# Kernel optimization log

Hardware: AMD Instinct MI355X
Metric: run time of the kernel (lower is better)

The kernel has to match this reference:

```python
"""Hybrid decoder block with parallel head groups (Hymba-style integration).

Each layer: sandwich-normalised single mixer sub-layer whose mixing width is split
into two head groups fed by ONE combined input projection:
  group A: chunked causal gMLP spatial gating (8 heads x 128 ch, chunks of 128 positions)
  group B: Griffin RG-LRU (width-4 causal depthwise conv + real-gated linear recurrence,
           8 block-diagonal gate blocks of 128 ch)
Each branch is multiplied by its own SiLU gate path (Mamba-block widening), RMS-normalised
per branch (Hymba branch norm / scale), concatenated and sent through ONE output projection.
After the post-norm residual add, a Gemma-3n style per-layer input embedding p[l] is
projected to D_MODEL, gated by sigmoid(W h), and added to the residual.

Inputs:  x (BATCH, SEQ, D_MODEL), p (DEPTH, BATCH, SEQ, 256), per-layer weights stacked on DEPTH.
Output:  (BATCH, SEQ, D_MODEL).
"""
import jax, jax.numpy as jnp
from jax import lax

D_MODEL = 2048
BATCH = 4
SEQ = 8192
DEPTH = 1

D_MIX = D_MODEL
D_GMLP = D_MIX // 2
D_LRU = D_MIX - D_GMLP
CHUNK = 128
GMLP_HEAD_DIM = 128
N_GMLP_HEADS = D_GMLP // GMLP_HEAD_DIM
LRU_BLOCK = 128
N_LRU_BLOCKS = D_LRU // LRU_BLOCK
CONV_WIDTH = 4
LRU_C = 8.0
D_PLE = 256
EPS = 1e-6
D_IN_PROJ = 3 * D_GMLP + 2 * D_LRU


def rmsnorm(x, g):
    xf = x.astype(jnp.float32)
    y = xf * lax.rsqrt(jnp.mean(xf * xf, axis=-1, keepdims=True) + EPS)
    return (y * g.astype(jnp.float32)).astype(x.dtype)


def layernorm(x, g, b):
    xf = x.astype(jnp.float32)
    mu = jnp.mean(xf, axis=-1, keepdims=True)
    xc = xf - mu
    y = xc * lax.rsqrt(jnp.mean(xc * xc, axis=-1, keepdims=True) + EPS)
    return (y * g.astype(jnp.float32) + b.astype(jnp.float32)).astype(x.dtype)


def gmlp_branch(u, v, ln_g, ln_b, w_s, b_s):
    bsz, s, _ = v.shape
    u = jax.nn.gelu(u)
    v = layernorm(jax.nn.gelu(v), ln_g, ln_b)
    vc = v.reshape(bsz, s // CHUNK, CHUNK, N_GMLP_HEADS, GMLP_HEAD_DIM)
    causal = jnp.tril(jnp.ones((CHUNK, CHUNK), dtype=bool))
    w = jnp.where(causal[None], w_s, jnp.zeros_like(w_s))
    mixed = jnp.einsum('hts,bcshd->bcthd', w, vc) + jnp.transpose(b_s)[None, None, :, :, None]
    return u * mixed.reshape(bsz, s, D_GMLP)


def _lin_rec_combine(left, right):
    a_l, b_l = left
    a_r, b_r = right
    return a_l * a_r, a_r * b_l + b_r


def rglru_branch(xb, conv_w, conv_b, w_a, b_a, w_x, b_x, lam):
    bsz, s, c = xb.shape
    xc = lax.conv_general_dilated(
        xb, conv_w, window_strides=(1,), padding=[(CONV_WIDTH - 1, 0)],
        dimension_numbers=('NWC', 'WIO', 'NWC'), feature_group_count=c) + conv_b
    xh = xc.reshape(bsz, s, N_LRU_BLOCKS, LRU_BLOCK)
    r = jax.nn.sigmoid(jnp.einsum('bshi,hij->bshj', xh, w_a) + b_a).reshape(bsz, s, c)
    i = jax.nn.sigmoid(jnp.einsum('bshi,hij->bshj', xh, w_x) + b_x).reshape(bsz, s, c)
    log_a = -LRU_C * r.astype(jnp.float32) * jax.nn.softplus(-lam.astype(jnp.float32))
    a = jnp.exp(log_a)
    mult = jnp.sqrt(-jnp.expm1(2.0 * log_a))
    is_first = (jnp.arange(s) == 0)[None, :, None]
    mult = jnp.where(is_first, jnp.ones_like(mult), mult)
    bt = mult * (i * xc).astype(jnp.float32)
    _, h = lax.associative_scan(_lin_rec_combine, (a, bt), axis=1)
    return h.astype(xb.dtype)


def setup_inputs(seed: int = 0) -> dict:
    key = jax.random.key(seed)
    ks = jax.random.split(key, 24)
    f32 = jnp.float32
    n = lambda k, shape, scale: jax.random.normal(k, shape, f32) * scale
    gain = lambda k, shape: 1.0 + 0.01 * jax.random.normal(k, shape, f32)
    x = jax.random.normal(ks[0], (BATCH, SEQ, D_MODEL), f32)
    p = jax.random.normal(ks[1], (DEPTH, BATCH, SEQ, D_PLE), f32)
    pre_g = gain(ks[2], (DEPTH, D_MODEL))
    w_in = n(ks[3], (DEPTH, D_MODEL, D_IN_PROJ), D_MODEL ** -0.5)
    gmlp_ln_g = gain(ks[4], (DEPTH, D_GMLP))
    gmlp_ln_b = n(ks[5], (DEPTH, D_GMLP), 0.01)
    gmlp_ws = n(ks[6], (DEPTH, N_GMLP_HEADS, CHUNK, CHUNK), CHUNK ** -0.5)
    gmlp_bs = gain(ks[7], (DEPTH, N_GMLP_HEADS, CHUNK))
    conv_w = n(ks[8], (DEPTH, CONV_WIDTH, 1, D_LRU), CONV_WIDTH ** -0.5)
    conv_b = n(ks[9], (DEPTH, D_LRU), 0.01)
    w_a = n(ks[10], (DEPTH, N_LRU_BLOCKS, LRU_BLOCK, LRU_BLOCK), LRU_BLOCK ** -0.5)
    b_a = n(ks[11], (DEPTH, N_LRU_BLOCKS, LRU_BLOCK), 0.01)
    w_x = n(ks[12], (DEPTH, N_LRU_BLOCKS, LRU_BLOCK, LRU_BLOCK), LRU_BLOCK ** -0.5)
    b_x = n(ks[13], (DEPTH, N_LRU_BLOCKS, LRU_BLOCK), 0.01)
    a0 = jax.random.uniform(ks[14], (DEPTH, D_LRU), f32, 0.9, 0.999)
    s0 = a0 ** (1.0 / LRU_C)
    lam = jnp.log(s0) - jnp.log1p(-s0)
    gmlp_out_g = gain(ks[15], (DEPTH, D_GMLP))
    lru_out_g = gain(ks[16], (DEPTH, D_LRU))
    w_out = n(ks[17], (DEPTH, D_MIX, D_MODEL), D_MIX ** -0.5)
    post_g = gain(ks[18], (DEPTH, D_MODEL))
    w_pe = n(ks[19], (DEPTH, D_PLE, D_MODEL), D_PLE ** -0.5)
    w_pg = n(ks[20], (DEPTH, D_MODEL, D_MODEL), D_MODEL ** -0.5)
    return {"x": x, "p": p, "pre_g": pre_g, "w_in": w_in, "gmlp_ln_g": gmlp_ln_g,
            "gmlp_ln_b": gmlp_ln_b, "gmlp_ws": gmlp_ws, "gmlp_bs": gmlp_bs,
            "conv_w": conv_w, "conv_b": conv_b, "w_a": w_a, "b_a": b_a, "w_x": w_x,
            "b_x": b_x, "lam": lam, "gmlp_out_g": gmlp_out_g, "lru_out_g": lru_out_g,
            "w_out": w_out, "post_g": post_g, "w_pe": w_pe, "w_pg": w_pg}


def reference(x, p, pre_g, w_in, gmlp_ln_g, gmlp_ln_b, gmlp_ws, gmlp_bs, conv_w, conv_b,
              w_a, b_a, w_x, b_x, lam, gmlp_out_g, lru_out_g, w_out, post_g, w_pe, w_pg):
    h = x
    splits = [D_GMLP, 2 * D_GMLP, 3 * D_GMLP, 3 * D_GMLP + D_LRU]
    for l in range(DEPTH):
        hn = rmsnorm(h, pre_g[l])
        z = hn @ w_in[l]
        u, v, gate_a, xb, gate_b = jnp.split(z, splits, axis=-1)
        ya = gmlp_branch(u, v, gmlp_ln_g[l], gmlp_ln_b[l], gmlp_ws[l], gmlp_bs[l]) * jax.nn.silu(gate_a)
        yb = rglru_branch(xb, conv_w[l], conv_b[l], w_a[l], b_a[l], w_x[l], b_x[l], lam[l]) * jax.nn.silu(gate_b)
        y = jnp.concatenate([rmsnorm(ya, gmlp_out_g[l]), rmsnorm(yb, lru_out_g[l])], axis=-1)
        h = h + rmsnorm(y @ w_out[l], post_g[l])
        h = h + (p[l] @ w_pe[l]) * jax.nn.sigmoid(h @ w_pg[l])
    return h
```

## Files before the change

kernel.hip:

```cpp
#define MK_N_LAUNCHES 8
#include <hip/hip_runtime.h>
#include <hip/hip_cooperative_groups.h>
#include <cstdio>
#include <cstdint>
namespace cg = cooperative_groups;
namespace pg8 {
#define PG8_LAS __attribute__((address_space(3)))
typedef unsigned short bf16_t;
typedef short bf16x8 __attribute__((ext_vector_type(8)));
typedef float f32x4 __attribute__((ext_vector_type(4)));
typedef unsigned u32x4 __attribute__((ext_vector_type(4)));
constexpr int BM = 256, BK = 64, HALF = 128, HTB = HALF * BK * 2  , STAGE_BYTES = 8 * HTB, NXCD = 8, WGM = 8;

__host__ __device__ __forceinline__ int lds_byte(int r, int c) { const int st = (r >> 4) * 2 + (c >> 5), rr = r & 15, cc = c & 31, ob = rr * 64 + cc * 2; return st * 1024 + (ob ^ (((ob >> 9) & 1) << 5)); }
__host__ __device__ __forceinline__ void stage_rc(int b, int& R, int& C) { const int st = b / 1024, sb = b % 1024, swz = sb ^ (((sb >> 9) & 1) << 5); R = (st >> 1) * 16 + swz / 64; C = (st & 1) * 32 + (swz % 64) / 2; }
__host__ __device__ __forceinline__ int perm32(int rho) { const int n = rho >> 4, i = rho & 15; return 8 * (i >> 2) + 4 * n + (i & 3); }

struct Unit { int pm, pn; };
struct Gemm { const bf16_t* A; const bf16_t* Bt; int M, N, K; };

struct StaticOrder {
    int nM, nN, nwg, G, c;
    __host__ __device__ void init(int M, int N, int G_, int c_) { nM = M / BM; nN = N / BM; nwg = nM * nN; G = G_; c = c_; }
    __host__ __device__ bool next(int i, Unit& u) const {
// ... 95 lines not shown
                for (int bj = 0; bj < 2; ++bj)
#pragma unroll
                    for (int n = 0; n < 2; ++n) { const size_t o2 = off + bj * HALF + n * 16;
                        const f32x4 h1 = *(const f32x4*)(out + o2); const u32x2 pw = *(const u32x2*)(pe + o2); const f32x4 a = acc[ai][bj][m][n];
                        f32x4 r;
                        r[0] = h1[0] + __uint_as_float(pw.x << 16) * fast_sigmoid(a[0]);
                        r[1] = h1[1] + __uint_as_float(pw.x & 0xffff0000u) * fast_sigmoid(a[1]);
                        r[2] = h1[2] + __uint_as_float(pw.y << 16) * fast_sigmoid(a[2]);
                        r[3] = h1[3] + __uint_as_float(pw.y & 0xffff0000u) * fast_sigmoid(a[3]);
                        *(f32x4*)(out + o2) = r; }
                asm volatile("" ::: "memory"); }
    }
};

template <class Epi, class Sched, bool ALIGN_EPI = false, bool SP2 = false>
__device__ __forceinline__ void gemm_phase(PG8_LAS unsigned char* lds, const Gemm g, const Sched& S, const Epi& E) {
    const int tid = threadIdx.x, wid = __builtin_amdgcn_readfirstlane(tid >> 6), lane = tid & 63, wr = wid >> 2, wc = wid & 3, fr = lane & 15, fq = lane >> 4;
    const int K = g.K, nt = K / BK;
    unsigned voffA[2], voffB[2];
#pragma unroll
    for (int i = 0; i < 2; ++i) { int R, C; stage_rc(tid * 16 + i * 8192, R, C); const int Rb = Epi::PERM ? ((R & ~31) + perm32(R & 31)) : R;
        voffA[i] = (unsigned)(R * K + C) * 2u; voffB[i] = (unsigned)(Rb * K + C) * 2u; }
    const size_t kstep = (size_t)(BK * 2);
    const size_t hstep = (size_t)HALF * K * 2;
    const size_t tstep = 2 * hstep;
    const unsigned ldsw = (unsigned)wid * 1024u;
    const int aoff = lds_byte(wr * 64 + fr, fq * 8), boff = lds_byte(wc * 32 + fr, fq * 8);
#define PG8_SA(b, h) (((b) * 2 + (h)) * HTB)
#define PG8_SB(b, h) ((4 + (b) * 2 + (h)) * HTB)
#define PG8_STAGE(bufoff, gbase, voff) do { _Pragma("unroll") for (int _i = 0; _i < 2; ++_i) \
        __builtin_amdgcn_global_load_lds((const unsigned*)((const char*)(gbase) + (voff)[_i]), (PG8_LAS unsigned*)(lds + (bufoff) + ldsw + _i * 8192), 16, 0, 0); } while (0)
#define PG8_LDA(dst, b, h) do { _Pragma("unroll") for (int m = 0; m < 4; ++m) _Pragma("unroll") for (int k = 0; k < 2; ++k) dst[m][k] = *(const PG8_LAS bf16x8*)(lds + PG8_SA(b, h) + aoff + m * 2048 + k * 1024); } while (0)
// ... 140 lines not shown
typedef unsigned u32x4 __attribute__((ext_vector_type(4)));
typedef unsigned u32x2 __attribute__((ext_vector_type(2)));
typedef short bf16x8 __attribute__((ext_vector_type(8)));

__device__ __forceinline__ unsigned f2bf(float f) { unsigned u = __builtin_bit_cast(unsigned, f); return (u + 0x7fffu + ((u >> 16) & 1u)) >> 16; }
__device__ __forceinline__ unsigned pk2(float lo, float hi) { return f2bf(lo) | (f2bf(hi) << 16); }
__device__ __forceinline__ float bflo(unsigned w) { return __uint_as_float(w << 16); }
__device__ __forceinline__ float bfhi(unsigned w) { return __uint_as_float(w & 0xffff0000u); }
__device__ __forceinline__ float wave_sum(float v) {
#pragma unroll
    for (int o = 1; o < 64; o <<= 1) v += __shfl_xor(v, o);
    return v;
}
__device__ __forceinline__ float sigmoidf_(float x) { return __builtin_amdgcn_rcpf(1.0f + __expf(-x)); }

struct Frame {
    LAS uchar* lds;
    int tid, lane, wave, G, bid;
    const float* in[21]; float* out; uchar* ws;
};

__device__ __forceinline__ void p0_transpose_item(const float* W, int K, int N, bf16* WT, LAS float* scr, int item, int lane, const float* ks0, const float* ks1, int ksplit) {
    const int nblk = N / 32, kb = item / nblk, nb = item % nblk, k0 = 64 * kb, n0 = 32 * nb;
#pragma unroll 8
    for (int i = 0; i < 32; ++i) { const int kk = 2 * i + (lane >> 5); float v = W[(size_t)(k0 + kk) * N + n0 + (lane & 31)];
        if (ks0) { const int k = k0 + kk; v *= (k < ksplit) ? ks0[k] : ks1[k - ksplit]; }
        scr[kk * 33 + (lane & 31)] = v; }
    asm volatile("s_waitcnt lgkmcnt(0)" ::: "memory");
    const int c = lane & 7;
#pragma unroll
    for (int j = 0; j < 4; ++j) { const int n = (lane >> 3) + 8 * j; const LAS float* s = scr + (8 * c) * 33 + n;
        u32x4 o; o.x = pk2(s[0 * 33], s[1 * 33]); o.y = pk2(s[2 * 33], s[3 * 33]); o.z = pk2(s[4 * 33], s[5 * 33]); o.w = pk2(s[6 * 33], s[7 * 33]);
        *(u32x4*)(WT + (size_t)(n0 + n) * K + k0 + 8 * c) = o; }
    asm volatile("s_waitcnt lgkmcnt(0)" ::: "memory");
}

__device__ __forceinline__ void p0_prologue(Frame& F) {
    LAS float* scr = (LAS float*)(F.lds + F.wave * 16384);
    const int gw = F.bid * NWAVES + F.wave, NGW = F.G * NWAVES;
    const float* w_in = F.in[3]; const float* w_out = F.in[17]; const float* w_pe = F.in[19]; const float* w_pg = F.in[20];
    const float* w_a = F.in[10]; const float* w_x = F.in[12];
    bf16* WIN = (bf16*)(F.ws + WS_WIN); bf16* WOUT = (bf16*)(F.ws + WS_WOUT); bf16* WPG = (bf16*)(F.ws + WS_WPG); bf16* WPE = (bf16*)(F.ws + WS_WPE);
    bf16* WA = (bf16*)(F.ws + WS_WA); bf16* WX = (bf16*)(F.ws + WS_WX); bf16* WSM = (bf16*)(F.ws + WS_WSM);
    constexpr int I_IN = (DM / 64) * (NZ / 32), I_OUT = (DM / 64) * (DM / 32), I_PG = I_OUT, I_PE = (DP / 64) * (DM / 32), I_SM = 16 * 8;
    constexpr int NITEMS = I_IN + I_OUT + I_PG + I_PE + I_SM;
    for (int it = gw; it < NITEMS; it += NGW) {
        int r = it;
        if (r < I_IN) { p0_transpose_item(w_in, DM, NZ, WIN, scr, r, F.lane, nullptr, nullptr, 0); continue; } r -= I_IN;
        if (r < I_OUT) { p0_transpose_item(w_out, DM, DM, WOUT, scr, r, F.lane, F.in[15], F.in[16], DG); continue; } r -= I_OUT;
        if (r < I_PG) { p0_transpose_item(w_pg, DM, DM, WPG, scr, r, F.lane, nullptr, nullptr, 0); continue; } r -= I_PG;
        if (r < I_PE) { p0_transpose_item(w_pe, DP, DM, WPE, scr, r, F.lane, nullptr, nullptr, 0); continue; } r -= I_PE;
        { const int mat = r >> 3, sub = r & 7;
          const float* src = (mat < 8 ? w_a : w_x) + (size_t)(mat & 7) * 16384; bf16* dst = (mat < 8 ? WA : WX) + (size_t)(mat & 7) * 16384;
          p0_transpose_item(src, 128, 128, dst, scr, sub, F.lane, nullptr, nullptr, 0); }
    }
    { const float* ws_ = F.in[6]; const int gt = F.bid * NTHR + F.tid, NGT = F.G * NTHR;
      for (int i = gt; i < NH * CHK * CHK / 2; i += NGT) { const int e = 2 * i, s = e & 127, t = (e >> 7) & 127; const f32x2 v = *(const f32x2*)(ws_ + e);
          ((unsigned*)WSM)[i] = pk2(s <= t ? v.x : 0.f, (s + 1) <= t ? v.y : 0.f); } }
    { const float* x = F.in[0]; const float* pg = F.in[2]; bf16* A1 = (bf16*)(F.ws + WS_A1);
      for (int m = gw; m < M; m += NGW) {
          const f32x4* xr = (const f32x4*)(x + (size_t)m * DM) + F.lane; f32x4 v[8]; float ss = 0.f;
#pragma unroll
          for (int j = 0; j < 8; ++j) { v[j] = xr[64 * j]; ss += (v[j].x * v[j].x + v[j].y * v[j].y) + (v[j].z * v[j].z + v[j].w * v[j].w); }
          const float rstd = 1.0f / sqrtf(wave_sum(ss) * (1.0f / DM) + EPS);
          u32x2* o8 = (u32x2*)(A1 + (size_t)m * DM) + F.lane;
#pragma unroll
          for (int j = 0; j < 8; ++j) { const f32x4 g = ((const f32x4*)pg)[F.lane + 64 * j];
              u32x2 o; o.x = pk2(v[j].x * rstd * g.x, v[j].y * rstd * g.y); o.y = pk2(v[j].z * rstd * g.z, v[j].w * rstd * g.w); o8[64 * j] = o; }
      } }
    { const float* p = F.in[1]; bf16* PB = (bf16*)(F.ws + WS_PBF); const size_t gt = (size_t)F.bid * NTHR + F.tid, NGT = (size_t)F.G * NTHR;
      for (size_t i = gt; i < (size_t)M * DP / 8; i += NGT) { const f32x4 a = ((const f32x4*)p)[2 * i], b = ((const f32x4*)p)[2 * i + 1];
          u32x4 o; o.x = pk2(a.x, a.y); o.y = pk2(a.z, a.w); o.z = pk2(b.x, b.y); o.w = pk2(b.z, b.w); ((u32x4*)PB)[i] = o; } }
}

__device__ __forceinline__ int sw16(int row) { return (row ^ (row >> 3)) & 15; }
__device__ __forceinline__ int img_off(int row, int chunk) { return row * 256 + ((chunk ^ sw16(row)) << 4); }
__device__ __forceinline__ void load_img(LAS uchar* img, const bf16* src, int tid) {
#pragma unroll
    for (int i = 0; i < 4; ++i) { const int q = tid + NTHR * i, row = q >> 4, ch = q & 15; const u32x4 v = *(const u32x4*)(src + row * 128 + ch * 8); *(LAS u32x4*)(img + img_off(row, ch)) = v; }
}
#define DPP_F(oldv, srcv, ctrl) __builtin_bit_cast(float, __builtin_amdgcn_update_dpp(__builtin_bit_cast(int, (float)(oldv)), __builtin_bit_cast(int, (float)(srcv)), (ctrl), 0xf, 0xf, false))

__device__ __forceinline__ void gmlp_unit(Frame& F, int c, int h) {
    const int tid = F.tid, lane = F.lane, w = F.wave, fr = lane & 15, fq = lane >> 4;
    const int t0 = c * CHK, tg4 = tid >> 4, cg = tid & 15;
    const bf16* Z = (const bf16*)(F.ws + WS_Z); bf16* Y = (bf16*)(F.ws + WS_Y);
    const f32x2* vst = (const f32x2*)(F.ws + WS_VST); float* SSA = (float*)(F.ws + WS_SSA);
    LAS f32x2* stat = (LAS f32x2*)(F.lds + MISC_STAT); LAS float* part = (LAS float*)(F.lds + MISC_PART);
    u32x4 gv[4], uu[4], gg[4];
#pragma unroll
    for (int j = 0; j < 4; ++j) { const bf16* zr = Z + (size_t)(t0 + 4 * tg4 + j) * NZ + 128 * h + 8 * cg;
        uu[j] = *(const u32x4*)zr; gv[j] = *(const u32x4*)(zr + DG); gg[j] = *(const u32x4*)(zr + 2 * DG); }
    if (tid < 128) { const f32x2* vp = vst + (size_t)(t0 + tid) * 16; float s = 0.f, q = 0.f;
#pragma unroll
        for (int k = 0; k < 16; ++k) { const f32x2 v = vp[k]; s += v.x; q += v.y; }
        const float mean = s * (1.0f / DG); float var = q * (1.0f / DG) - mean * mean; var = var > 0.f ? var : 0.f;
        stat[tid] = (f32x2){mean, 1.0f / sqrtf(var + EPS)}; }
    __syncthreads();
    {
        const float* lg = F.in[4] + 128 * h + 8 * cg; const float* lb = F.in[5] + 128 * h + 8 * cg;
        const f32x4 g0 = *(const f32x4*)lg, g1 = *(const f32x4*)(lg + 4), b0 = *(const f32x4*)lb, b1 = *(const f32x4*)(lb + 4);
        const float gsc[8] = {g0.x, g0.y, g0.z, g0.w, g1.x, g1.y, g1.z, g1.w}, bsc[8] = {b0.x, b0.y, b0.z, b0.w, b1.x, b1.y, b1.z, b1.w};
        float nv[4][8];
#pragma unroll
        for (int j = 0; j < 4; ++j) { const f32x2 st = stat[4 * tg4 + j]; const unsigned wv[4] = {gv[j].x, gv[j].y, gv[j].z, gv[j].w};
#pragma unroll
            for (int k = 0; k < 4; ++k) { nv[j][2 * k] = (bflo(wv[k]) - st.x) * st.y * gsc[2 * k] + bsc[2 * k]; nv[j][2 * k + 1] = (bfhi(wv[k]) - st.x) * st.y * gsc[2 * k + 1] + bsc[2 * k + 1]; } }
#pragma unroll
        for (int cc = 0; cc < 8; ++cc) { const int d = 8 * cg + cc; u32x2 o; o.x = pk2(nv[0][cc], nv[1][cc]); o.y = pk2(nv[2][cc], nv[3][cc]);
            *(LAS u32x2*)(F.lds + IMG0 + d * 256 + (((tg4 >> 1) ^ sw16(d)) << 4) + (tg4 & 1) * 8) = o; }
#pragma unroll
        for (int j = 0; j < 4; ++j) { *(LAS u32x4*)(F.lds + IMG2 + img_off(4 * tg4 + j, cg)) = uu[j]; *(LAS u32x4*)(F.lds + IMG3 + img_off(4 * tg4 + j, cg)) = gg[j]; }
    }
    __syncthreads();
    f32x4 acc[8];
#pragma unroll
    for (int T = 0; T < 8; ++T) acc[T] = (f32x4){0.f, 0.f, 0.f, 0.f};
    bf16x8 af[4];
#pragma unroll
    for (int kk = 0; kk < 4; ++kk) af[kk] = *(const LAS bf16x8*)(F.lds + IMG0 + img_off(16 * w + fr, 4 * kk + fq));
#pragma unroll
    for (int T = 0; T < 8; ++T)
#pragma unroll
        for (int kk = 0; kk <= (T >> 1); ++kk) { const bf16x8 bfr = *(const LAS bf16x8*)(F.lds + IMG1 + img_off(16 * T + fr, 4 * kk + fq));
            acc[T] = __builtin_amdgcn_mfma_f32_16x16x32_bf16(af[kk], bfr, acc[T], 0, 0, 0); }
    const float* bs = F.in[7] + h * CHK;
#pragma unroll
    for (int T = 0; T < 8; ++T) { const int t = 16 * T + fr; const float bsv = bs[t];
        const int o = img_off(t, 2 * w + (fq >> 1)) + (fq & 1) * 8;
        const u32x2 uw = *(const LAS u32x2*)(F.lds + IMG2 + o), gw = *(const LAS u32x2*)(F.lds + IMG3 + o);
        const float y0 = bflo(uw.x) * (acc[T][0] + bsv) * bflo(gw.x), y1 = bfhi(uw.x) * (acc[T][1] + bsv) * bfhi(gw.x);
        const float y2 = bflo(uw.y) * (acc[T][2] + bsv) * bflo(gw.y), y3 = bfhi(uw.y) * (acc[T][3] + bsv) * bfhi(gw.y);
        float q = (y0 * y0 + y1 * y1) + (y2 * y2 + y3 * y3);
        u32x2 ow; ow.x = pk2(y0, y1); ow.y = pk2(y2, y3);
        *(u32x2*)(Y + (size_t)(t0 + t) * DM + 128 * h + 16 * w + 4 * fq) = ow;
        q += __shfl_xor(q, 16); q += __shfl_xor(q, 32);
        if (fq == 0) part[w * 128 + t] = q; }
    __syncthreads();
    if (tid < 128) { float s = 0.f;
#pragma unroll
        for (int k = 0; k < 8; ++k) s += part[k * 128 + tid];
        SSA[(size_t)(t0 + tid) * 8 + h] = s; }
}

template <bool APPLY>
__device__ __forceinline__ void lru_unit(Frame& F, int c, int h) {
    const int tid = F.tid, lane = F.lane, w = F.wave, fr = lane & 15, fq = lane >> 4;
    const int t0 = c * CHK, tseq0 = t0 & (SEQ - 1), tg4 = tid >> 4, cg = tid & 15;
    const bf16* Z = (const bf16*)(F.ws + WS_Z); bf16* Y = (bf16*)(F.ws + WS_Y);
    f32x2* AGG = (f32x2*)(F.ws + WS_AGG); float* SSB = (float*)(F.ws + WS_SSB);
    LAS float* part = (LAS float*)(F.lds + MISC_PART); LAS f32x2* cpart = (LAS f32x2*)(F.lds + MISC_CPART);
    u32x4 xb[7], gg[4];
#pragma unroll
    for (int k = 0; k < 7; ++k) { const int trel = 4 * tg4 - 3 + k;
        if (tseq0 + trel >= 0) xb[k] = *(const u32x4*)(Z + (size_t)(t0 + trel) * NZ + 3 * DG + 128 * h + 8 * cg); else xb[k] = (u32x4){0u, 0u, 0u, 0u}; }
    if (APPLY) {
#pragma unroll
        for (int j = 0; j < 4; ++j) gg[j] = *(const u32x4*)(Z + (size_t)(t0 + 4 * tg4 + j) * NZ + 4 * DG + 128 * h + 8 * cg);
        const int ch = tid & 127, pt = tid >> 7, cs = c & 63, cb0 = c - cs; const int lo = 16 * pt, hi = (16 * pt + 16 < cs) ? 16 * pt + 16 : cs;
        float A = 1.f, B = 0.f;
        for (int cc = lo; cc < hi; ++cc) { const f32x2 ab = AGG[(size_t)(cb0 + cc) * DL + 128 * h + ch]; B = ab.x * B + ab.y; A = ab.x * A; }
        cpart[pt * 128 + ch] = (f32x2){A, B};
    }
    {
        const float* cw = F.in[8] + 128 * h + 8 * cg; const float* cbp = F.in[9] + 128 * h + 8 * cg;
        float wk[4][8], cbv[8];
#pragma unroll
        for (int k = 0; k < 4; ++k) { const f32x4 a = *(const f32x4*)(cw + k * DL), b = *(const f32x4*)(cw + k * DL + 4);
            wk[k][0] = a.x; wk[k][1] = a.y; wk[k][2] = a.z; wk[k][3] = a.w; wk[k][4] = b.x; wk[k][5] = b.y; wk[k][6] = b.z; wk[k][7] = b.w; }
        { const f32x4 a = *(const f32x4*)cbp, b = *(const f32x4*)(cbp + 4); cbv[0] = a.x; cbv[1] = a.y; cbv[2] = a.z; cbv[3] = a.w; cbv[4] = b.x; cbv[5] = b.y; cbv[6] = b.z; cbv[7] = b.w; }
        float xc[4][8];
#pragma unroll
        for (int j = 0; j < 4; ++j)
#pragma unroll
            for (int e = 0; e < 8; ++e) xc[j][e] = cbv[e];
#pragma unroll
        for (int k = 0; k < 7; ++k) { const unsigned wv[4] = {xb[k].x, xb[k].y, xb[k].z, xb[k].w};
#pragma unroll
            for (int e2 = 0; e2 < 4; ++e2) { const float lo_ = bflo(wv[e2]), hi_ = bfhi(wv[e2]);
#pragma unroll
// ... 8 lines not shown
#pragma unroll
    for (int T = 0; T < 8; ++T) { accA[T] = (f32x4){0.f, 0.f, 0.f, 0.f}; accX[T] = (f32x4){0.f, 0.f, 0.f, 0.f}; }
    {
        bf16x8 afa[4], afx[4];
#pragma unroll
        for (int kk = 0; kk < 4; ++kk) { afa[kk] = *(const LAS bf16x8*)(F.lds + IMG1 + img_off(16 * w + fr, 4 * kk + fq)); afx[kk] = *(const LAS bf16x8*)(F.lds + IMG2 + img_off(16 * w + fr, 4 * kk + fq)); }
#pragma unroll
        for (int T = 0; T < 8; ++T)
#pragma unroll
            for (int kk = 0; kk < 4; ++kk) { const bf16x8 bfr = *(const LAS bf16x8*)(F.lds + IMG0 + img_off(16 * T + fr, 4 * kk + fq));
                accA[T] = __builtin_amdgcn_mfma_f32_16x16x32_bf16(afa[kk], bfr, accA[T], 0, 0, 0);
                accX[T] = __builtin_amdgcn_mfma_f32_16x16x32_bf16(afx[kk], bfr, accX[T], 0, 0, 0); }
    }
    const int chl = 16 * w + 4 * fq;
    float ba[4], bx[4], sp[4], H[4], Ap[4];
    { const f32x4 a = *(const f32x4*)(F.in[11] + 128 * h + chl), b = *(const f32x4*)(F.in[13] + 128 * h + chl), lm = *(const f32x4*)(F.in[14] + 128 * h + chl);
      ba[0] = a.x; ba[1] = a.y; ba[2] = a.z; ba[3] = a.w; bx[0] = b.x; bx[1] = b.y; bx[2] = b.z; bx[3] = b.w;
      const float lmv[4] = {lm.x, lm.y, lm.z, lm.w};
#pragma unroll
      for (int r = 0; r < 4; ++r) { const float xx = -lmv[r]; sp[r] = (xx > 0.f ? xx : 0.f) + log1pf(__expf(-fabsf(xx))); } }
#pragma unroll
    for (int r = 0; r < 4; ++r) { H[r] = 0.f; Ap[r] = 1.f; }
    if (APPLY) {
#pragma unroll
        for (int r = 0; r < 4; ++r) { float hh = 0.f;
#pragma unroll
            for (int p = 0; p < 4; ++p) { const f32x2 ab = cpart[p * 128 + chl + r]; hh = ab.x * hh + ab.y; }
            H[r] = hh; } }
#pragma unroll
    for (int T = 0; T < 8; ++T) { const int t = 16 * T + fr; const bool first = (tseq0 + t) == 0;
        const int o = img_off(t, 2 * w + (fq >> 1)) + (fq & 1) * 8;
// ... 25 lines not shown
            *(u32x2*)(Y + (size_t)(t0 + t) * DM + DG + 128 * h + chl) = ow;
            q += __shfl_xor(q, 16); q += __shfl_xor(q, 32);
            if (fq == 0) part[w * 128 + t] = q;
        }
    }
    if (!APPLY) { if (fr == 0) {
#pragma unroll
        for (int r = 0; r < 4; ++r) AGG[(size_t)c * DL + 128 * h + chl + r] = (f32x2){Ap[r], H[r]}; } }
    __syncthreads();
    if (APPLY) { if (tid < 128) { float s = 0.f;
#pragma unroll
        for (int k = 0; k < 8; ++k) s += part[k * 128 + tid];
        SSB[(size_t)(t0 + tid) * 8 + h] = s; } }
}

struct Args { const float* in[21]; float* out; unsigned char* ws; int ph_lo, ph_hi; };
__global__ void __launch_bounds__(NTHR, 2) mk_fwd(Args args) {
    extern __shared__ __attribute__((aligned(16))) unsigned char lds_raw[];
    Frame F;
    F.lds = (LAS uchar*)lds_raw; F.tid = threadIdx.x; F.lane = F.tid & 63; F.wave = __builtin_amdgcn_readfirstlane(F.tid >> 6); F.G = gridDim.x; F.bid = blockIdx.x;
#pragma unroll
    for (int i = 0; i < 21; ++i) F.in[i] = args.in[i];
    F.out = args.out; F.ws = args.ws;
    const int lo = args.ph_lo, hi = args.ph_hi;
#define IN(k) (lo <= (k) && (k) < hi)
#if MK_N_LAUNCHES == 1
#define SEAM(k) do { if (IN(k) && IN((k) + 1)) cg::this_grid().sync(); } while (0)
#else
#define SEAM(k) do { } while (0)
#endif
    uchar* ws = args.ws;
    bf16* A1 = (bf16*)(ws + WS_A1); bf16* Zb = (bf16*)(ws + WS_Z); bf16* Yb = (bf16*)(ws + WS_Y); bf16* Ob = (bf16*)(ws + WS_O); bf16* PEb = (bf16*)(ws + WS_PE);

    if (IN(0)) { p0_prologue(F); __syncthreads(); }
    SEAM(0);
    if (IN(1)) {
        { pg8::Gemm g{A1, (const bf16*)(ws + WS_WIN), M, NZ, DM}; pg8::StaticOrder S; S.init(M, NZ, F.G, F.bid);
          pg8::EpiZ E{Zb, NZ, (pg8::f32x2*)(ws + WS_VST)};
          pg8::gemm_phase<pg8::EpiZ, pg8::StaticOrder, true, true>(F.lds, g, S, E); }
        { pg8::Gemm g{(const bf16*)(ws + WS_PBF), (const bf16*)(ws + WS_WPE), M, DM, DP}; pg8::StaticOrder S; S.init(M, DM, F.G, F.bid);
          pg8::EpiPlain E{PEb, DM};
          pg8::gemm_phase<pg8::EpiPlain, pg8::StaticOrder, true, true>(F.lds, g, S, E); }
    }
    SEAM(1);
    if (IN(2)) {
        int cur = -1;
        for (int u = F.bid; u < 2048; u += F.G) { const int h = u & 7, c = u >> 3;
            if (h != cur) { __syncthreads(); load_img(F.lds + IMG1, (const bf16*)(ws + WS_WSM) + (size_t)h * 16384, F.tid); cur = h; }
            gmlp_unit(F, c, h); }
        cur = -1;
        for (int u = F.bid; u < 2048; u += F.G) { const int h = u & 7, c = u >> 3;
            if (h != cur) { __syncthreads(); load_img(F.lds + IMG1, (const bf16*)(ws + WS_WA) + (size_t)h * 16384, F.tid); load_img(F.lds + IMG2, (const bf16*)(ws + WS_WX) + (size_t)h * 16384, F.tid); cur = h; }
            lru_unit<false>(F, c, h); }
        __syncthreads();
    }
    SEAM(2);
    if (IN(3)) {
        int cur = -1;
        for (int u = F.bid; u < 2048; u += F.G) { const int h = u & 7, c = u >> 3;
            if (h != cur) { __syncthreads(); load_img(F.lds + IMG1, (const bf16*)(ws + WS_WA) + (size_t)h * 16384, F.tid); load_img(F.lds + IMG2, (const bf16*)(ws + WS_WX) + (size_t)h * 16384, F.tid); cur = h; }
            lru_unit<true>(F, c, h); }
        __syncthreads();
    }
    SEAM(3);
    if (IN(4)) {
        const float* SSA = (const float*)(ws + WS_SSA); const float* SSB = (const float*)(ws + WS_SSB);
        const int gw = F.bid * NWAVES + F.wave, NGW = F.G * NWAVES;
        for (int m = gw; m < M; m += NGW) {
            const f32x4 a0 = *(const f32x4*)(SSA + (size_t)m * 8), a1 = *(const f32x4*)(SSA + (size_t)m * 8 + 4), b0 = *(const f32x4*)(SSB + (size_t)m * 8), b1 = *(const f32x4*)(SSB + (size_t)m * 8 + 4);
            const float ra = 1.0f / sqrtf(((a0.x + a0.y) + (a0.z + a0.w) + (a1.x + a1.y) + (a1.z + a1.w)) * (1.0f / DG) + EPS);
            const float rb = 1.0f / sqrtf(((b0.x + b0.y) + (b0.z + b0.w) + (b1.x + b1.y) + (b1.z + b1.w)) * (1.0f / DL) + EPS);
            u32x4* yr = (u32x4*)(Yb + (size_t)m * DM) + F.lane;
#pragma unroll
            for (int j = 0; j < 4; ++j) { const float sc = j < 2 ? ra : rb; u32x4 v = yr[64 * j];
                v.x = pk2(bflo(v.x) * sc, bfhi(v.x) * sc); v.y = pk2(bflo(v.y) * sc, bfhi(v.y) * sc); v.z = pk2(bflo(v.z) * sc, bfhi(v.z) * sc); v.w = pk2(bflo(v.w) * sc, bfhi(v.w) * sc);
                yr[64 * j] = v; }
        }
    }
    SEAM(4);
    if (IN(5)) {
        pg8::Gemm g{Yb, (const bf16*)(ws + WS_WOUT), M, DM, DM}; pg8::StaticOrder S; S.init(M, DM, F.G, F.bid);
        pg8::EpiO E{Ob, DM, (float*)(ws + WS_SSO)};
        pg8::gemm_phase<pg8::EpiO, pg8::StaticOrder, true, true>(F.lds, g, S, E);
    }
    SEAM(5);
    if (IN(6)) {
        const float* SSO = (const float*)(ws + WS_SSO); const float* x = F.in[0]; const float* pg = F.in[18];
        const int gw = F.bid * NWAVES + F.wave, NGW = F.G * NWAVES;
        for (int m = gw; m < M; m += NGW) {
            float s = (F.lane < 32) ? SSO[(size_t)m * 32 + F.lane] : 0.f; s = wave_sum(s);
            const float rstd = 1.0f / sqrtf(s * (1.0f / DM) + EPS);
            const f32x4* xr = (const f32x4*)(x + (size_t)m * DM) + F.lane; const u32x2* orow = (const u32x2*)(Ob + (size_t)m * DM) + F.lane;
            f32x4* outr = (f32x4*)(F.out + (size_t)m * DM) + F.lane; u32x2* hr = (u32x2*)(A1 + (size_t)m * DM) + F.lane;
#pragma unroll
            for (int j = 0; j < 8; ++j) { const f32x4 xv = xr[64 * j]; const u32x2 ov = orow[64 * j]; const f32x4 g = ((const f32x4*)pg)[F.lane + 64 * j];
                f32x4 hv; hv.x = xv.x + bflo(ov.x) * rstd * g.x; hv.y = xv.y + bfhi(ov.x) * rstd * g.y; hv.z = xv.z + bflo(ov.y) * rstd * g.z; hv.w = xv.w + bfhi(ov.y) * rstd * g.w;
                outr[64 * j] = hv; u32x2 hb; hb.x = pk2(hv.x, hv.y); hb.y = pk2(hv.z, hv.w); hr[64 * j] = hb; }
        }
    }
    SEAM(6);
    if (IN(7)) {
        pg8::Gemm g{A1, (const bf16*)(ws + WS_WPG), M, DM, DM}; pg8::StaticOrder S; S.init(M, DM, F.G, F.bid);
        pg8::EpiOut E{F.out, PEb, DM};
        pg8::gemm_phase<pg8::EpiOut, pg8::StaticOrder, true, true>(F.lds, g, S, E);
    }
#undef IN
#undef SEAM
}

extern "C" void kernel_launch(void* const* d_in, const int* in_sizes, int n_in, void* d_out, int out_size, void* d_ws, size_t ws_size, hipStream_t stream) {
    static int grid = 0;
    if (grid == 0) {
        if (n_in != 21 || in_sizes[0] != M * DM || out_size != M * DM || ws_size < WS_END) { fprintf(stderr, "kernel_launch: unexpected problem (n_in %d, in0 %d, out %d, ws %zu); nothing launched\n", n_in, n_in > 0 ? in_sizes[0] : -1, out_size, ws_size); grid = -1; return; }
        int dev = 0, cus = 0, per_cu = 0;
        if (hipGetDevice(&dev) != hipSuccess || hipDeviceGetAttribute(&cus, hipDeviceAttributeMultiprocessorCount, dev) != hipSuccess) { fprintf(stderr, "kernel_launch: device query failed\n"); grid = -1; return; }
        if (hipFuncSetAttribute((const void*)mk_fwd, hipFuncAttributeMaxDynamicSharedMemorySize, LDS_BYTES) != hipSuccess) { fprintf(stderr, "kernel_launch: hipFuncSetAttribute failed\n"); grid = -1; return; }
        if (hipOccupancyMaxActiveBlocksPerMultiprocessor(&per_cu, (const void*)mk_fwd, NTHR, LDS_BYTES) != hipSuccess || per_cu < 1) { fprintf(stderr, "kernel_launch: occupancy query says %d blocks per CU\n", per_cu); per_cu = 1; }
        (void)hipGetLastError();
        grid = cus;
// ... 17 lines not shown
```

Measured before the change: 1.838 ms.

## Fuse phases into one persistent launch with custom hierarchical XCD barrier

Collapses the eight per-phase kernel launches into a single persistent launch. Phase seams now use a hand-written two-level barrier: blocks on the same XCD sync first, then one leader per XCD syncs across XCDs. It also rematerializes lane, wave and kernarg pointers at each phase via SGPR-pinned asm, which lowers register pressure from the arrays held in the frame. This aims to remove launch overhead and the cost of cooperative grid sync. The trade-off is spin-wait polling with a timeout fallback, a workspace region reserved for barrier counters, and reliance on all blocks being co-resident.

```diff
diff --git a/kernel.hip b/kernel.hip
--- a/kernel.hip
+++ b/kernel.hip
@@ -1,4 +1,4 @@
-#define MK_N_LAUNCHES 8
+#define MK_N_LAUNCHES 1
 #include <hip/hip_runtime.h>
 #include <hip/hip_cooperative_groups.h>
 #include <cstdio>
@@ -133,8 +133,9 @@
 };
 
 template <class Epi, class Sched, bool ALIGN_EPI = false, bool SP2 = false>
-__device__ __forceinline__ void gemm_phase(PG8_LAS unsigned char* lds, const Gemm g, const Sched& S, const Epi& E) {
-    const int tid = threadIdx.x, wid = __builtin_amdgcn_readfirstlane(tid >> 6), lane = tid & 63, wr = wid >> 2, wc = wid & 3, fr = lane & 15, fq = lane >> 4;
+__device__ __forceinline__ void gemm_phase(PG8_LAS unsigned char* lds, const Gemm g, const Sched& S, const Epi& E, int tid_in) {
+    int tid_ = tid_in; asm volatile("" : "+v"(tid_));
+    const int tid = tid_, wid = __builtin_amdgcn_readfirstlane(tid >> 6), lane = tid & 63, wr = wid >> 2, wc = wid & 3, fr = lane & 15, fq = lane >> 4;
     const int K = g.K, nt = K / BK;
     unsigned voffA[2], voffB[2];
 #pragma unroll
@@ -305,11 +306,17 @@
 }
 __device__ __forceinline__ float sigmoidf_(float x) { return __builtin_amdgcn_rcpf(1.0f + __expf(-x)); }
 
+struct Args { const float* in[21]; float* out; unsigned char* ws; int ph_lo, ph_hi; };
+typedef const __attribute__((address_space(4))) Args* ArgP;
 struct Frame {
     LAS uchar* lds;
     int tid, lane, wave, G, bid;
-    const float* in[21]; float* out; uchar* ws;
+    int wv;
+    ArgP ap;
 };
+#define PHASE_BEGIN(F) do { int w_ = (F).wv; unsigned z_ = 0u; ArgP a_ = (ArgP)__builtin_amdgcn_kernarg_segment_ptr(); asm volatile("" : "+s"(w_), "+s"(a_), "+s"(z_)); \
+    const int l_ = (int)__builtin_amdgcn_mbcnt_hi(~0u, __builtin_amdgcn_mbcnt_lo(~0u, z_));     \
+    (F).lane = l_; (F).wave = w_; (F).tid = w_ * 64 + l_; (F).ap = a_; } while (0)
 
 __device__ __forceinline__ void p0_transpose_item(const float* W, int K, int N, bf16* WT, LAS float* scr, int item, int lane, const float* ks0, const float* ks1, int ksplit) {
     const int nblk = N / 32, kb = item / nblk, nb = item % nblk, k0 = 64 * kb, n0 = 32 * nb;
@@ -329,26 +336,26 @@
 __device__ __forceinline__ void p0_prologue(Frame& F) {
     LAS float* scr = (LAS float*)(F.lds + F.wave * 16384);
     const int gw = F.bid * NWAVES + F.wave, NGW = F.G * NWAVES;
-    const float* w_in = F.in[3]; const float* w_out = F.in[17]; const float* w_pe = F.in[19]; const float* w_pg = F.in[20];
-    const float* w_a = F.in[10]; const float* w_x = F.in[12];
-    bf16* WIN = (bf16*)(F.ws + WS_WIN); bf16* WOUT = (bf16*)(F.ws + WS_WOUT); bf16* WPG = (bf16*)(F.ws + WS_WPG); bf16* WPE = (bf16*)(F.ws + WS_WPE);
-    bf16* WA = (bf16*)(F.ws + WS_WA); bf16* WX = (bf16*)(F.ws + WS_WX); bf16* WSM = (bf16*)(F.ws + WS_WSM);
+    const float* w_in = F.ap->in[3]; const float* w_out = F.ap->in[17]; const float* w_pe = F.ap->in[19]; const float* w_pg = F.ap->in[20];
+    const float* w_a = F.ap->in[10]; const float* w_x = F.ap->in[12];
+    bf16* WIN = (bf16*)(((uchar*)F.ap->ws) + WS_WIN); bf16* WOUT = (bf16*)(((uchar*)F.ap->ws) + WS_WOUT); bf16* WPG = (bf16*)(((uchar*)F.ap->ws) + WS_WPG); bf16* WPE = (bf16*)(((uchar*)F.ap->ws) + WS_WPE);
+    bf16* WA = (bf16*)(((uchar*)F.ap->ws) + WS_WA); bf16* WX = (bf16*)(((uchar*)F.ap->ws) + WS_WX); bf16* WSM = (bf16*)(((uchar*)F.ap->ws) + WS_WSM);
     constexpr int I_IN = (DM / 64) * (NZ / 32), I_OUT = (DM / 64) * (DM / 32), I_PG = I_OUT, I_PE = (DP / 64) * (DM / 32), I_SM = 16 * 8;
     constexpr int NITEMS = I_IN + I_OUT + I_PG + I_PE + I_SM;
     for (int it = gw; it < NITEMS; it += NGW) {
         int r = it;
         if (r < I_IN) { p0_transpose_item(w_in, DM, NZ, WIN, scr, r, F.lane, nullptr, nullptr, 0); continue; } r -= I_IN;
-        if (r < I_OUT) { p0_transpose_item(w_out, DM, DM, WOUT, scr, r, F.lane, F.in[15], F.in[16], DG); continue; } r -= I_OUT;
+        if (r < I_OUT) { p0_transpose_item(w_out, DM, DM, WOUT, scr, r, F.lane, F.ap->in[15], F.ap->in[16], DG); continue; } r -= I_OUT;
         if (r < I_PG) { p0_transpose_item(w_pg, DM, DM, WPG, scr, r, F.lane, nullptr, nullptr, 0); continue; } r -= I_PG;
         if (r < I_PE) { p0_transpose_item(w_pe, DP, DM, WPE, scr, r, F.lane, nullptr, nullptr, 0); continue; } r -= I_PE;
         { const int mat = r >> 3, sub = r & 7;
           const float* src = (mat < 8 ? w_a : w_x) + (size_t)(mat & 7) * 16384; bf16* dst = (mat < 8 ? WA : WX) + (size_t)(mat & 7) * 16384;
           p0_transpose_item(src, 128, 128, dst, scr, sub, F.lane, nullptr, nullptr, 0); }
     }
-    { const float* ws_ = F.in[6]; const int gt = F.bid * NTHR + F.tid, NGT = F.G * NTHR;
+    { const float* ws_ = F.ap->in[6]; const int gt = F.bid * NTHR + F.tid, NGT = F.G * NTHR;
       for (int i = gt; i < NH * CHK * CHK / 2; i += NGT) { const int e = 2 * i, s = e & 127, t = (e >> 7) & 127; const f32x2 v = *(const f32x2*)(ws_ + e);
           ((unsigned*)WSM)[i] = pk2(s <= t ? v.x : 0.f, (s + 1) <= t ? v.y : 0.f); } }
-    { const float* x = F.in[0]; const float* pg = F.in[2]; bf16* A1 = (bf16*)(F.ws + WS_A1);
+    { const float* x = F.ap->in[0]; const float* pg = F.ap->in[2]; bf16* A1 = (bf16*)(((uchar*)F.ap->ws) + WS_A1);
       for (int m = gw; m < M; m += NGW) {
           const f32x4* xr = (const f32x4*)(x + (size_t)m * DM) + F.lane; f32x4 v[8]; float ss = 0.f;
 #pragma unroll
@@ -359,7 +366,7 @@
           for (int j = 0; j < 8; ++j) { const f32x4 g = ((const f32x4*)pg)[F.lane + 64 * j];
               u32x2 o; o.x = pk2(v[j].x * rstd * g.x, v[j].y * rstd * g.y); o.y = pk2(v[j].z * rstd * g.z, v[j].w * rstd * g.w); o8[64 * j] = o; }
       } }
-    { const float* p = F.in[1]; bf16* PB = (bf16*)(F.ws + WS_PBF); const size_t gt = (size_t)F.bid * NTHR + F.tid, NGT = (size_t)F.G * NTHR;
+    { const float* p = F.ap->in[1]; bf16* PB = (bf16*)(((uchar*)F.ap->ws) + WS_PBF); const size_t gt = (size_t)F.bid * NTHR + F.tid, NGT = (size_t)F.G * NTHR;
       for (size_t i = gt; i < (size_t)M * DP / 8; i += NGT) { const f32x4 a = ((const f32x4*)p)[2 * i], b = ((const f32x4*)p)[2 * i + 1];
           u32x4 o; o.x = pk2(a.x, a.y); o.y = pk2(a.z, a.w); o.z = pk2(b.x, b.y); o.w = pk2(b.z, b.w); ((u32x4*)PB)[i] = o; } }
 }
@@ -375,8 +382,8 @@
 __device__ __forceinline__ void gmlp_unit(Frame& F, int c, int h) {
     const int tid = F.tid, lane = F.lane, w = F.wave, fr = lane & 15, fq = lane >> 4;
     const int t0 = c * CHK, tg4 = tid >> 4, cg = tid & 15;
-    const bf16* Z = (const bf16*)(F.ws + WS_Z); bf16* Y = (bf16*)(F.ws + WS_Y);
-    const f32x2* vst = (const f32x2*)(F.ws + WS_VST); float* SSA = (float*)(F.ws + WS_SSA);
+    const bf16* Z = (const bf16*)(((uchar*)F.ap->ws) + WS_Z); bf16* Y = (bf16*)(((uchar*)F.ap->ws) + WS_Y);
+    const f32x2* vst = (const f32x2*)(((uchar*)F.ap->ws) + WS_VST); float* SSA = (float*)(((uchar*)F.ap->ws) + WS_SSA);
     LAS f32x2* stat = (LAS f32x2*)(F.lds + MISC_STAT); LAS float* part = (LAS float*)(F.lds + MISC_PART);
     u32x4 gv[4], uu[4], gg[4];
 #pragma unroll
@@ -389,7 +396,7 @@
         stat[tid] = (f32x2){mean, 1.0f / sqrtf(var + EPS)}; }
     __syncthreads();
     {
-        const float* lg = F.in[4] + 128 * h + 8 * cg; const float* lb = F.in[5] + 128 * h + 8 * cg;
+        const float* lg = F.ap->in[4] + 128 * h + 8 * cg; const float* lb = F.ap->in[5] + 128 * h + 8 * cg;
         const f32x4 g0 = *(const f32x4*)lg, g1 = *(const f32x4*)(lg + 4), b0 = *(const f32x4*)lb, b1 = *(const f32x4*)(lb + 4);
         const float gsc[8] = {g0.x, g0.y, g0.z, g0.w, g1.x, g1.y, g1.z, g1.w}, bsc[8] = {b0.x, b0.y, b0.z, b0.w, b1.x, b1.y, b1.z, b1.w};
         float nv[4][8];
@@ -415,7 +422,7 @@
 #pragma unroll
         for (int kk = 0; kk <= (T >> 1); ++kk) { const bf16x8 bfr = *(const LAS bf16x8*)(F.lds + IMG1 + img_off(16 * T + fr, 4 * kk + fq));
             acc[T] = __builtin_amdgcn_mfma_f32_16x16x32_bf16(af[kk], bfr, acc[T], 0, 0, 0); }
-    const float* bs = F.in[7] + h * CHK;
+    const float* bs = F.ap->in[7] + h * CHK;
 #pragma unroll
     for (int T = 0; T < 8; ++T) { const int t = 16 * T + fr; const float bsv = bs[t];
         const int o = img_off(t, 2 * w + (fq >> 1)) + (fq & 1) * 8;
@@ -438,8 +445,8 @@
 __device__ __forceinline__ void lru_unit(Frame& F, int c, int h) {
     const int tid = F.tid, lane = F.lane, w = F.wave, fr = lane & 15, fq = lane >> 4;
     const int t0 = c * CHK, tseq0 = t0 & (SEQ - 1), tg4 = tid >> 4, cg = tid & 15;
-    const bf16* Z = (const bf16*)(F.ws + WS_Z); bf16* Y = (bf16*)(F.ws + WS_Y);
-    f32x2* AGG = (f32x2*)(F.ws + WS_AGG); float* SSB = (float*)(F.ws + WS_SSB);
+    const bf16* Z = (const bf16*)(((uchar*)F.ap->ws) + WS_Z); bf16* Y = (bf16*)(((uchar*)F.ap->ws) + WS_Y);
+    f32x2* AGG = (f32x2*)(((uchar*)F.ap->ws) + WS_AGG); float* SSB = (float*)(((uchar*)F.ap->ws) + WS_SSB);
     LAS float* part = (LAS float*)(F.lds + MISC_PART); LAS f32x2* cpart = (LAS f32x2*)(F.lds + MISC_CPART);
     u32x4 xb[7], gg[4];
 #pragma unroll
@@ -454,7 +461,7 @@
         cpart[pt * 128 + ch] = (f32x2){A, B};
     }
     {
-        const float* cw = F.in[8] + 128 * h + 8 * cg; const float* cbp = F.in[9] + 128 * h + 8 * cg;
+        const float* cw = F.ap->in[8] + 128 * h + 8 * cg; const float* cbp = F.ap->in[9] + 128 * h + 8 * cg;
         float wk[4][8], cbv[8];
 #pragma unroll
         for (int k = 0; k < 4; ++k) { const f32x4 a = *(const f32x4*)(cw + k * DL), b = *(const f32x4*)(cw + k * DL + 4);
@@ -493,7 +500,7 @@
     }
     const int chl = 16 * w + 4 * fq;
     float ba[4], bx[4], sp[4], H[4], Ap[4];
-    { const f32x4 a = *(const f32x4*)(F.in[11] + 128 * h + chl), b = *(const f32x4*)(F.in[13] + 128 * h + chl), lm = *(const f32x4*)(F.in[14] + 128 * h + chl);
+    { const f32x4 a = *(const f32x4*)(F.ap->in[11] + 128 * h + chl), b = *(const f32x4*)(F.ap->in[13] + 128 * h + chl), lm = *(const f32x4*)(F.ap->in[14] + 128 * h + chl);
       ba[0] = a.x; ba[1] = a.y; ba[2] = a.z; ba[3] = a.w; bx[0] = b.x; bx[1] = b.y; bx[2] = b.z; bx[3] = b.w;
       const float lmv[4] = {lm.x, lm.y, lm.z, lm.w};
 #pragma unroll
@@ -549,57 +556,125 @@
         SSB[(size_t)(t0 + tid) * 8 + h] = s; } }
 }
 
-struct Args { const float* in[21]; float* out; unsigned char* ws; int ph_lo, ph_hi; };
-__global__ void __launch_bounds__(NTHR, 2) mk_fwd(Args args) {
+#define XB_TMO      128
+#define XB_XCNT(j)  (256  + 64 * (j))
+#define XB_XSUB(j)  (1280 + 64 * (j))
+#define XB_XGEN(j)  (2304 + 64 * (j))
+#define XB_TOP      3328
+#define XB_TOPGEN   3392
+#define XCD_BAR_WORDS 3456
+#define XB_SPIN_CAP (1u << 18)
+constexpr int LDS_BARST = MISC + 15 * 1024;
+__device__ __forceinline__ unsigned xb_ld(unsigned* p)              { return __hip_atomic_load(p, __ATOMIC_RELAXED, __HIP_MEMORY_SCOPE_AGENT); }
+__device__ __forceinline__ unsigned xb_add(unsigned* p, unsigned v) { return __hip_atomic_fetch_add(p, v, __ATOMIC_RELAXED, __HIP_MEMORY_SCOPE_AGENT); }
+__device__ __forceinline__ unsigned xb_xcc_id() { return (unsigned)__builtin_amdgcn_s_getreg((3 << 11) | 20) & 0xFu; }
+#define XB_SPIN(cond, bar) do { unsigned _sp = 0; while (cond) { __builtin_amdgcn_s_sleep(1); \
+    if ((++_sp & 255u) == 0u) { if (xb_ld(&(bar)[XB_TMO])) break; if (_sp > XB_SPIN_CAP) { atomicAdd(&(bar)[XB_TMO], 1u); break; } } } } while (0)
+__device__ __forceinline__ void xcd_barrier_complete(unsigned* bar, unsigned x, unsigned& nloc, unsigned& nx) {
+    const unsigned G = gridDim.x;
+    unsigned sum, cnt, mine, sp = 0u;
+    for (;;) {
+        sum = 0u; cnt = 0u; mine = 0u;
+#pragma unroll
+        for (unsigned j = 0; j < 16; ++j) { const unsigned c = xb_ld(&bar[XB_XCNT(j)]); sum += c; cnt += (c > 0u) ? 1u : 0u; mine = (j == x) ? c : mine; }
+        if (sum == G) break;
+        __builtin_amdgcn_s_sleep(1);
+        if ((++sp & 255u) == 0u) { if (xb_ld(&bar[XB_TMO])) break; if (sp > XB_SPIN_CAP) { atomicAdd(&bar[XB_TMO], 1u); break; } }
+    }
+    nloc = mine > 0u ? mine : 1u; nx = cnt > 0u ? cnt : 1u;
+}
+__device__ __forceinline__ void xcd_barrier(unsigned* bar, volatile LAS unsigned* st, int tid) {
+    asm volatile("s_waitcnt vmcnt(0)" ::: "memory");
+    __syncthreads();
+    if (tid == 0) {
+        const unsigned x = xb_xcc_id();
+        __builtin_amdgcn_s_waitcnt(0);
+        unsigned nloc = st[0], nx = st[1];
+        if (nloc == 0u) { xcd_barrier_complete(bar, x, nloc, nx); st[0] = nloc; st[1] = nx; }
+        const unsigned old = xb_add(&bar[XB_XSUB(x)], 1u);
+        const unsigned gen = old / nloc;
+        if (old + 1u == (gen + 1u) * nloc) {
+            __builtin_amdgcn_fence(__ATOMIC_RELEASE, "agent");
+            asm volatile("s_waitcnt vmcnt(0)" ::: "memory");
+            const unsigned og = xb_add(&bar[XB_TOP], 1u);
+            const unsigned tg = og / nx;
+            if (og + 1u == (tg + 1u) * nx) xb_add(&bar[XB_TOPGEN], 1u);
+            else XB_SPIN(xb_ld(&bar[XB_TOPGEN]) == tg, bar);
+            __builtin_amdgcn_fence(__ATOMIC_ACQUIRE, "agent");
+            xb_add(&bar[XB_XGEN(x)], 1u);
+            asm volatile("s_waitcnt vmcnt(0)" ::: "memory");
+        } else {
+            XB_SPIN(xb_ld(&bar[XB_XGEN(x)]) == gen, bar);
+            __builtin_amdgcn_fence(__ATOMIC_ACQUIRE, "agent");
+            asm volatile("s_waitcnt vmcnt(0)" ::: "memory");
+        }
+    }
+    __syncthreads();
+}
+
+__global__ void __launch_bounds__(NTHR, 2) mk_fwd(Args args_unused) {
     extern __shared__ __attribute__((aligned(16))) unsigned char lds_raw[];
     Frame F;
-    F.lds = (LAS uchar*)lds_raw; F.tid = threadIdx.x; F.lane = F.tid & 63; F.wave = __builtin_amdgcn_readfirstlane(F.tid >> 6); F.G = gridDim.x; F.bid = blockIdx.x;
-#pragma unroll
-    for (int i = 0; i < 21; ++i) F.in[i] = args.in[i];
-    F.out = args.out; F.ws = args.ws;
-    const int lo = args.ph_lo, hi = args.ph_hi;
+    F.lds = (LAS uchar*)lds_raw; F.G = gridDim.x; F.bid = blockIdx.x; F.wv = __builtin_amdgcn_readfirstlane((int)threadIdx.x >> 6);
+    PHASE_BEGIN(F);
+    const int lo = F.ap->ph_lo, hi = F.ap->ph_hi;
 #define IN(k) (lo <= (k) && (k) < hi)
 #if MK_N_LAUNCHES == 1
-#define SEAM(k) do { if (IN(k) && IN((k) + 1)) cg::this_grid().sync(); } while (0)
+#define SEAM(k) do { if (IN(k) && IN((k) + 1)) { PHASE_BEGIN(F); xcd_barrier((unsigned*)F.ap->ws, (volatile LAS unsigned*)(F.lds + LDS_BARST), F.tid); } } while (0)
 #else
 #define SEAM(k) do { } while (0)
 #endif
-    uchar* ws = args.ws;
-    bf16* A1 = (bf16*)(ws + WS_A1); bf16* Zb = (bf16*)(ws + WS_Z); bf16* Yb = (bf16*)(ws + WS_Y); bf16* Ob = (bf16*)(ws + WS_O); bf16* PEb = (bf16*)(ws + WS_PE);
-
-    if (IN(0)) { p0_prologue(F); __syncthreads(); }
-    SEAM(0);
+#define WSB(off) ((bf16*)((uchar*)F.ap->ws + (off)))
+#define WSF(off) ((float*)((uchar*)F.ap->ws + (off)))
+
+    if (F.tid < 2) ((volatile LAS unsigned*)(F.lds + LDS_BARST))[F.tid] = 0u;
+    if (IN(0)) {
+#if MK_N_LAUNCHES == 1
+        if (F.bid == 0) { unsigned* bw = (unsigned*)F.ap->ws; for (int i = F.tid; i < 4096; i += NTHR) __hip_atomic_store(bw + i, 0u, __ATOMIC_RELAXED, __HIP_MEMORY_SCOPE_AGENT); }
+#endif
+        p0_prologue(F); __syncthreads(); }
+#if MK_N_LAUNCHES == 1
+    cg::this_grid().sync();
+    PHASE_BEGIN(F);
+    if (F.tid == 0) (void)xb_add((unsigned*)F.ap->ws + XB_XCNT(xb_xcc_id()), 1u);
+#endif
     if (IN(1)) {
-        { pg8::Gemm g{A1, (const bf16*)(ws + WS_WIN), M, NZ, DM}; pg8::StaticOrder S; S.init(M, NZ, F.G, F.bid);
-          pg8::EpiZ E{Zb, NZ, (pg8::f32x2*)(ws + WS_VST)};
-          pg8::gemm_phase<pg8::EpiZ, pg8::StaticOrder, true, true>(F.lds, g, S, E); }
-        { pg8::Gemm g{(const bf16*)(ws + WS_PBF), (const bf16*)(ws + WS_WPE), M, DM, DP}; pg8::StaticOrder S; S.init(M, DM, F.G, F.bid);
-          pg8::EpiPlain E{PEb, DM};
-          pg8::gemm_phase<pg8::EpiPlain, pg8::StaticOrder, true, true>(F.lds, g, S, E); }
+        PHASE_BEGIN(F);
+        { pg8::Gemm g{WSB(WS_A1), WSB(WS_WIN), M, NZ, DM}; pg8::StaticOrder S; S.init(M, NZ, F.G, F.bid);
+          pg8::EpiZ E{WSB(WS_Z), NZ, (pg8::f32x2*)WSF(WS_VST)};
+          pg8::gemm_phase<pg8::EpiZ, pg8::StaticOrder, true, true>(F.lds, g, S, E, F.tid); }
+        PHASE_BEGIN(F);
+        { pg8::Gemm g{WSB(WS_PBF), WSB(WS_WPE), M, DM, DP}; pg8::StaticOrder S; S.init(M, DM, F.G, F.bid);
+          pg8::EpiPlain E{WSB(WS_PE), DM};
+          pg8::gemm_phase<pg8::EpiPlain, pg8::StaticOrder, true, true>(F.lds, g, S, E, F.tid); }
     }
     SEAM(1);
     if (IN(2)) {
+        PHASE_BEGIN(F);
         int cur = -1;
         for (int u = F.bid; u < 2048; u += F.G) { const int h = u & 7, c = u >> 3;
-            if (h != cur) { __syncthreads(); load_img(F.lds + IMG1, (const bf16*)(ws + WS_WSM) + (size_t)h * 16384, F.tid); cur = h; }
+            if (h != cur) { __syncthreads(); load_img(F.lds + IMG1, WSB(WS_WSM) + (size_t)h * 16384, F.tid); cur = h; }
             gmlp_unit(F, c, h); }
+        PHASE_BEGIN(F);
         cur = -1;
         for (int u = F.bid; u < 2048; u += F.G) { const int h = u & 7, c = u >> 3;
-            if (h != cur) { __syncthreads(); load_img(F.lds + IMG1, (const bf16*)(ws + WS_WA) + (size_t)h * 16384, F.tid); load_img(F.lds + IMG2, (const bf16*)(ws + WS_WX) + (size_t)h * 16384, F.tid); cur = h; }
+            if (h != cur) { __syncthreads(); load_img(F.lds + IMG1, WSB(WS_WA) + (size_t)h * 16384, F.tid); load_img(F.lds + IMG2, WSB(WS_WX) + (size_t)h * 16384, F.tid); cur = h; }
             lru_unit<false>(F, c, h); }
         __syncthreads();
     }
     SEAM(2);
     if (IN(3)) {
+        PHASE_BEGIN(F);
         int cur = -1;
         for (int u = F.bid; u < 2048; u += F.G) { const int h = u & 7, c = u >> 3;
-            if (h != cur) { __syncthreads(); load_img(F.lds + IMG1, (const bf16*)(ws + WS_WA) + (size_t)h * 16384, F.tid); load_img(F.lds + IMG2, (const bf16*)(ws + WS_WX) + (size_t)h * 16384, F.tid); cur = h; }
+            if (h != cur) { __syncthreads(); load_img(F.lds + IMG1, WSB(WS_WA) + (size_t)h * 16384, F.tid); load_img(F.lds + IMG2, WSB(WS_WX) + (size_t)h * 16384, F.tid); cur = h; }
             lru_unit<true>(F, c, h); }
         __syncthreads();
     }
     SEAM(3);
     if (IN(4)) {
-        const float* SSA = (const float*)(ws + WS_SSA); const float* SSB = (const float*)(ws + WS_SSB);
+        PHASE_BEGIN(F);
+        const float* SSA = WSF(WS_SSA); const float* SSB = WSF(WS_SSB); bf16* Yb = WSB(WS_Y);
         const int gw = F.bid * NWAVES + F.wave, NGW = F.G * NWAVES;
         for (int m = gw; m < M; m += NGW) {
             const f32x4 a0 = *(const f32x4*)(SSA + (size_t)m * 8), a1 = *(const f32x4*)(SSA + (size_t)m * 8 + 4), b0 = *(const f32x4*)(SSB + (size_t)m * 8), b1 = *(const f32x4*)(SSB + (size_t)m * 8 + 4);
@@ -614,19 +689,21 @@
     }
     SEAM(4);
     if (IN(5)) {
-        pg8::Gemm g{Yb, (const bf16*)(ws + WS_WOUT), M, DM, DM}; pg8::StaticOrder S; S.init(M, DM, F.G, F.bid);
-        pg8::EpiO E{Ob, DM, (float*)(ws + WS_SSO)};
-        pg8::gemm_phase<pg8::EpiO, pg8::StaticOrder, true, true>(F.lds, g, S, E);
+        PHASE_BEGIN(F);
+        pg8::Gemm g{WSB(WS_Y), WSB(WS_WOUT), M, DM, DM}; pg8::StaticOrder S; S.init(M, DM, F.G, F.bid);
+        pg8::EpiO E{WSB(WS_O), DM, WSF(WS_SSO)};
+        pg8::gemm_phase<pg8::EpiO, pg8::StaticOrder, true, true>(F.lds, g, S, E, F.tid);
     }
     SEAM(5);
     if (IN(6)) {
-        const float* SSO = (const float*)(ws + WS_SSO); const float* x = F.in[0]; const float* pg = F.in[18];
+        PHASE_BEGIN(F);
+        const float* SSO = WSF(WS_SSO); const float* x = F.ap->in[0]; const float* pg = F.ap->in[18]; const bf16* Ob = WSB(WS_O); bf16* H1 = WSB(WS_A1); float* outp = (float*)F.ap->out;
         const int gw = F.bid * NWAVES + F.wave, NGW = F.G * NWAVES;
         for (int m = gw; m < M; m += NGW) {
             float s = (F.lane < 32) ? SSO[(size_t)m * 32 + F.lane] : 0.f; s = wave_sum(s);
             const float rstd = 1.0f / sqrtf(s * (1.0f / DM) + EPS);
             const f32x4* xr = (const f32x4*)(x + (size_t)m * DM) + F.lane; const u32x2* orow = (const u32x2*)(Ob + (size_t)m * DM) + F.lane;
-            f32x4* outr = (f32x4*)(F.out + (size_t)m * DM) + F.lane; u32x2* hr = (u32x2*)(A1 + (size_t)m * DM) + F.lane;
+            f32x4* outr = (f32x4*)(outp + (size_t)m * DM) + F.lane; u32x2* hr = (u32x2*)(H1 + (size_t)m * DM) + F.lane;
 #pragma unroll
             for (int j = 0; j < 8; ++j) { const f32x4 xv = xr[64 * j]; const u32x2 ov = orow[64 * j]; const f32x4 g = ((const f32x4*)pg)[F.lane + 64 * j];
                 f32x4 hv; hv.x = xv.x + bflo(ov.x) * rstd * g.x; hv.y = xv.y + bfhi(ov.x) * rstd * g.y; hv.z = xv.z + bflo(ov.y) * rstd * g.z; hv.w = xv.w + bfhi(ov.y) * rstd * g.w;
@@ -635,9 +712,10 @@
     }
     SEAM(6);
     if (IN(7)) {
-        pg8::Gemm g{A1, (const bf16*)(ws + WS_WPG), M, DM, DM}; pg8::StaticOrder S; S.init(M, DM, F.G, F.bid);
-        pg8::EpiOut E{F.out, PEb, DM};
-        pg8::gemm_phase<pg8::EpiOut, pg8::StaticOrder, true, true>(F.lds, g, S, E);
+        PHASE_BEGIN(F);
+        pg8::Gemm g{WSB(WS_A1), WSB(WS_WPG), M, DM, DM}; pg8::StaticOrder S; S.init(M, DM, F.G, F.bid);
+        pg8::EpiOut E{(float*)F.ap->out, WSB(WS_PE), DM};
+        pg8::gemm_phase<pg8::EpiOut, pg8::StaticOrder, true, true>(F.lds, g, S, E, F.tid);
     }
 #undef IN
 #undef SEAM
```

Result: no change. 1.865 ms (+1.5%).
